# Optimization experiments

Hardware: AMD Instinct MI355X
Metric: run time of the kernel (lower is better)

The kernel has to match this reference:

```python
import math
import jax, jax.numpy as jnp
from jax import lax
import numpy as np

D_MODEL = 1024
BATCH = 8
SEQ = 4096
DEPTH = 4
DEC_BATCH = 2
DEC_SEQ = 16384

N_META = 16
GRID_W = 64
EPS = 1e-6
NEG = -1e30
S5_WIDTH = 256
S5_GROUP = 16
S5_GROUPS = S5_WIDTH // S5_GROUP
S5_STATE = 64
NA_HEADS = 8
NA_HEAD_DIM = 64
NA_WIDTH = NA_HEADS * NA_HEAD_DIM
NA_ROWS = 8
NA_COLS = 16
NA_QBLOCK = 16
NA_KBLOCK = NA_QBLOCK + NA_COLS
HG_HEADS = 4
HG_DK = 64
HG_DV = 64
HG_WIDTH = HG_HEADS * HG_DK
HG_CHUNK = 64
FFN_HIDDEN = -(-8 * D_MODEL // (3 * 256)) * 256
IN_SIZES = [S5_WIDTH, NA_WIDTH, NA_WIDTH, NA_WIDTH, HG_WIDTH, HG_WIDTH, HG_WIDTH, HG_WIDTH, HG_WIDTH, D_MODEL, D_MODEL, D_MODEL]
IN_WIDTH = sum(IN_SIZES)


def rms_norm(x, g):
    xf = x.astype(jnp.float32)
    y = xf * lax.rsqrt(jnp.mean(xf * xf, axis=-1, keepdims=True) + EPS)
    return (y * g.astype(jnp.float32)).astype(x.dtype)


def s5_scan_dir(u, a_re, a_im, log_dt, b_re, b_im, c_re, c_im, reverse):
    dt = jnp.exp(log_dt)[:, None]
    mag = jnp.exp(a_re * dt)
    lbar_re = mag * jnp.cos(a_im * dt)
    lbar_im = mag * jnp.sin(a_im * dt)
    den = a_re * a_re + a_im * a_im
    nr = lbar_re - 1.0
    ni = lbar_im
    z_re = (nr * a_re + ni * a_im) / den
    z_im = (ni * a_re - nr * a_im) / den
    bbar_re = z_re[..., None] * b_re - z_im[..., None] * b_im
    bbar_im = z_re[..., None] * b_im + z_im[..., None] * b_re
    bu_re = jnp.einsum('blgc,gpc->blgp', u, bbar_re)
    bu_im = jnp.einsum('blgc,gpc->blgp', u, bbar_im)
    lr = jnp.broadcast_to(lbar_re, bu_re.shape)
    li = jnp.broadcast_to(lbar_im, bu_re.shape)

    def combine(e1, e2):
        a1r, a1i, b1r, b1i = e1
        a2r, a2i, b2r, b2i = e2
        return (a1r * a2r - a1i * a2i, a1r * a2i + a1i * a2r,
                a2r * b1r - a2i * b1i + b2r, a2r * b1i + a2i * b1r + b2i)

    _, _, xr, xi = lax.associative_scan(combine, (lr, li, bu_re, bu_im), axis=1, reverse=reverse)
    return jnp.einsum('blgp,gcp->blgc', xr, c_re) - jnp.einsum('blgp,gcp->blgc', xi, c_im)


def s5_mixer(u, a_re, a_im, log_dt, b_re, b_im, c_re, c_im, d_skip, w_glu):
    f32 = jnp.float32
    bsz, L, _ = u.shape
    uf = u.astype(f32)
    ug = uf.reshape(bsz, L, S5_GROUPS, S5_GROUP)
    y = (s5_scan_dir(ug, a_re[0].astype(f32), a_im[0].astype(f32), log_dt[0].astype(f32), b_re[0].astype(f32),
                     b_im[0].astype(f32), c_re[0].astype(f32), c_im[0].astype(f32), False)
         + s5_scan_dir(ug, a_re[1].astype(f32), a_im[1].astype(f32), log_dt[1].astype(f32), b_re[1].astype(f32),
                       b_im[1].astype(f32), c_re[1].astype(f32), c_im[1].astype(f32), True))
    y = y.reshape(bsz, L, S5_WIDTH) + d_skip.astype(f32) * uf
    y = jax.nn.gelu(y)
    y = y * jax.nn.sigmoid(y @ w_glu.astype(f32))
    return y.astype(u.dtype)


def neighborhood_attention(q, k, v, rpb):
    bsz, L, _ = q.shape
    n_tok = L - N_META
    rows = n_tok // GRID_W
    kr = min(NA_ROWS, rows)
    scale = NA_HEAD_DIM ** -0.5
    q = q.reshape(bsz, L, NA_HEADS, NA_HEAD_DIM) * scale
    k = k.reshape(bsz, L, NA_HEADS, NA_HEAD_DIM)
    v = v.reshape(bsz, L, NA_HEADS, NA_HEAD_DIM)
    qm, km, vm = q[:, :N_META], k[:, :N_META], v[:, :N_META]
    sm = jnp.einsum('bqhd,bkhd->bhqk', qm, km).astype(jnp.float32)
    om = jnp.einsum('bhqk,bkhd->bqhd', jax.nn.softmax(sm, axis=-1).astype(v.dtype), vm)
    grid = lambda t: t[:, N_META:].reshape(bsz, rows, GRID_W, NA_HEADS, NA_HEAD_DIM)
    qg, kg, vg = grid(q), grid(k), grid(v)
    ncb = GRID_W // NA_QBLOCK
    qcols = np.arange(GRID_W).reshape(ncb, NA_QBLOCK)
    ks = np.clip(np.arange(ncb) * NA_QBLOCK - NA_COLS // 2, 0, GRID_W - NA_KBLOCK)
    kcols = ks[:, None] + np.arange(NA_KBLOCK)
    wstart = np.clip(qcols - NA_COLS // 2, 0, GRID_W - NA_COLS)
    colmask = (kcols[:, None, :] >= wstart[..., None]) & (kcols[:, None, :] < wstart[..., None] + NA_COLS)
    dcol = np.clip(kcols[:, None, :] - qcols[..., None], -(NA_COLS - 1), NA_COLS - 1) + NA_COLS - 1
    mask = np.broadcast_to(colmask[:, :, None, :], (ncb, NA_QBLOCK, kr, NA_KBLOCK)).reshape(ncb, NA_QBLOCK, kr * NA_KBLOCK)
    rpb = rpb.astype(jnp.float32)

    def row_fn(args):
        r, q_row = args
        rs = jnp.clip(r - NA_ROWS // 2, 0, rows - kr)
        k_strip = lax.dynamic_slice_in_dim(kg, rs, kr, axis=1)
        v_strip = lax.dynamic_slice_in_dim(vg, rs, kr, axis=1)
        k_blk = k_strip[:, :, kcols].transpose(0, 2, 1, 3, 4, 5).reshape(bsz, ncb, kr * NA_KBLOCK, NA_HEADS, NA_HEAD_DIM)
        v_blk = v_strip[:, :, kcols].transpose(0, 2, 1, 3, 4, 5).reshape(bsz, ncb, kr * NA_KBLOCK, NA_HEADS, NA_HEAD_DIM)
        q_blk = q_row.reshape(bsz, ncb, NA_QBLOCK, NA_HEADS, NA_HEAD_DIM)
        drow = rs + jnp.arange(kr) - r + NA_ROWS - 1
        bias = rpb[:, drow][:, :, dcol]
        bias = bias.transpose(0, 2, 3, 1, 4).reshape(NA_HEADS, ncb, NA_QBLOCK, kr * NA_KBLOCK)
        s_loc = jnp.einsum('bnqhd,bnkhd->bhnqk', q_blk, k_blk).astype(jnp.float32) + bias
        s_loc = jnp.where(mask, s_loc, NEG)
        s_meta = jnp.einsum('bnqhd,bmhd->bhnqm', q_blk, km).astype(jnp.float32)
        p = jax.nn.softmax(jnp.concatenate([s_meta, s_loc], axis=-1), axis=-1).astype(v.dtype)
        o = (jnp.einsum('bhnqm,bmhd->bnqhd', p[..., :N_META], vm)
             + jnp.einsum('bhnqk,bnkhd->bnqhd', p[..., N_META:], v_blk))
        return o.reshape(bsz, GRID_W, NA_HEADS, NA_HEAD_DIM)

    og = lax.map(row_fn, (jnp.arange(rows), qg.transpose(1, 0, 2, 3, 4)))
    og = og.transpose(1, 0, 2, 3, 4).reshape(bsz, n_tok, NA_WIDTH)
    return jnp.concatenate([om.reshape(bsz, N_META, NA_WIDTH), og], axis=1)


def chunk_recurrence(q, k, v, g):
    bsz, Lp, nh, dk = q.shape
    dv = v.shape[-1]
    nc = Lp // HG_CHUNK
    to_chunks = lambda t: t.reshape(bsz, nc, HG_CHUNK, nh, t.shape[-1]).transpose(1, 0, 3, 2, 4)
    tri = np.tril(np.ones((HG_CHUNK, HG_CHUNK), dtype=bool))[:, :, None]

    def step(S, xs):
        qc, kc, vc, gc = xs
        b = jnp.cumsum(gc, axis=2)
        o_inter = jnp.einsum('bhcd,bhde->bhce', qc * jnp.exp(b), S)
        diff = b[:, :, :, None, :] - b[:, :, None, :, :]
        decay = jnp.where(tri, jnp.exp(jnp.where(tri, diff, 0.0)), 0.0)
        att = jnp.einsum('bhid,bhjd,bhijd->bhij', qc, kc, decay)
        o_intra = jnp.einsum('bhij,bhje->bhie', att, vc)
        b_last = b[:, :, -1:, :]
        S = jnp.exp(b_last[:, :, 0, :, None]) * S + jnp.einsum('bhjd,bhje->bhde', kc * jnp.exp(b_last - b), vc)
        return S, o_inter + o_intra

    S0 = jnp.zeros((bsz, nh, dk, dv), jnp.float32)
    _, o = lax.scan(step, S0, (to_chunks(q), to_chunks(k), to_chunks(v), to_chunks(g)))
    return o.transpose(1, 0, 3, 2, 4).reshape(bsz, Lp, nh, dv)


def hgrn2_mixer(q, f_fwd, f_bwd, i, g_out, lb, onorm_g):
    f32 = jnp.float32
    bsz, L, _ = q.shape
    pad = HG_CHUNK - N_META
    heads = lambda t: jnp.pad(t.astype(f32), ((0, 0), (pad, 0), (0, 0))).reshape(bsz, L + pad, HG_HEADS, -1)
    qh = heads(jax.nn.silu(q.astype(f32)))
    vh = heads(i)
    lb = lb.astype(f32)

    def gates(f):
        ff = f.astype(f32)
        fg = lb + (1.0 - lb) * jax.nn.sigmoid(ff)
        log_f = jnp.log(fg)
        kk = (1.0 - lb) * jax.nn.sigmoid(-ff)
        return heads(kk), heads(log_f)

    kf, gf = gates(f_fwd)
    kb, gb = gates(f_bwd)
    flip = lambda t: jnp.flip(t, axis=1)
    o = chunk_recurrence(qh, kf, vh, gf) + flip(chunk_recurrence(flip(qh), flip(kb), flip(vh), flip(gb)))
    o = o[:, pad:]
    o = o * lax.rsqrt(jnp.mean(o * o, axis=-1, keepdims=True) + EPS) * onorm_g.astype(f32)
    o = o.reshape(bsz, L, HG_WIDTH) * jax.nn.silu(g_out.astype(f32))
    return o.astype(q.dtype)


def hybrid_layer(h, lb, norm1_g, w_in, s5_a_re, s5_a_im, s5_log_dt, s5_b_re, s5_b_im, s5_c_re, s5_c_im,
                 s5_d, s5_w_glu, na_rpb, hg_onorm_g, w_up_a, w_up_b, w_up_c, w_o, norm2_g,
                 w_ffn_gate, w_ffn_up, w_ffn_down):
    xn = rms_norm(h, norm1_g)
    z = xn @ w_in
    (u_a, q_b, k_b, v_b, q_c, f_cf, f_cb, i_c, g_c, gt_a, gt_b, gt_c) = jnp.split(
        z, list(np.cumsum(IN_SIZES)[:-1]), axis=-1)
    y_a = s5_mixer(u_a, s5_a_re, s5_a_im, s5_log_dt, s5_b_re, s5_b_im, s5_c_re, s5_c_im, s5_d, s5_w_glu) @ w_up_a
    y_b = neighborhood_attention(q_b, k_b, v_b, na_rpb) @ w_up_b
    y_c = hgrn2_mixer(q_c, f_cf, f_cb, i_c, g_c, lb, hg_onorm_g) @ w_up_c
    mix = jax.nn.sigmoid(gt_a) * y_a + jax.nn.sigmoid(gt_b) * y_b + jax.nn.sigmoid(gt_c) * y_c
    h = h + mix @ w_o
    hn = rms_norm(h, norm2_g)
    h = h + (jax.nn.silu(hn @ w_ffn_gate) * (hn @ w_ffn_up)) @ w_ffn_down
    return h


def trunk(x, lbs, meta_tokens, norm1_g, w_in, s5_a_re, s5_a_im, s5_log_dt, s5_b_re, s5_b_im, s5_c_re, s5_c_im,
          s5_d, s5_w_glu, na_rpb, hg_onorm_g, w_up_a, w_up_b, w_up_c, w_o, norm2_g,
          w_ffn_gate, w_ffn_up, w_ffn_down, final_norm_g):
    bsz = x.shape[0]
    meta = jnp.broadcast_to(meta_tokens[None].astype(x.dtype), (bsz, N_META, D_MODEL))
    h = jnp.concatenate([meta, x], axis=1)
    for l in range(DEPTH):
        h = hybrid_layer(h, lbs[l], norm1_g[l], w_in[l], s5_a_re[l], s5_a_im[l], s5_log_dt[l], s5_b_re[l],
                         s5_b_im[l], s5_c_re[l], s5_c_im[l], s5_d[l], s5_w_glu[l], na_rpb[l], hg_onorm_g[l],
                         w_up_a[l], w_up_b[l], w_up_c[l], w_o[l], norm2_g[l],
                         w_ffn_gate[l], w_ffn_up[l], w_ffn_down[l])
    h = rms_norm(h, final_norm_g)
# ... rest of the reference not shown
```

## Files before the change

kernel.hip:

```cpp
#include <hip/hip_runtime.h>
#include <hip/hip_cooperative_groups.h>
#include <cstdio>
#include <cstdint>
namespace cg = cooperative_groups;

#define LAS __attribute__((address_space(3)))
typedef unsigned short bf16_t;
typedef short bf16x8 __attribute__((ext_vector_type(8)));
typedef float f32x4 __attribute__((ext_vector_type(4)));
typedef unsigned u32x4 __attribute__((ext_vector_type(4)));
typedef unsigned u32x2 __attribute__((ext_vector_type(2)));

#define WAVE_SYNC() asm volatile("s_waitcnt lgkmcnt(0)" ::: "memory")
__device__ __forceinline__ int opaque_tid() { int t = threadIdx.x; asm volatile("" : "+v"(t)); return t; }

__device__ __forceinline__ unsigned f2bf(float f) { unsigned u = __builtin_bit_cast(unsigned, f); return (u + 0x7fffu + ((u >> 16) & 1u)) >> 16; }
__device__ __forceinline__ unsigned pk2(float lo, float hi) { return f2bf(lo) | (f2bf(hi) << 16); }
__device__ __forceinline__ float bf2f(bf16_t b) { return __builtin_bit_cast(float, (unsigned)b << 16); }
__device__ __forceinline__ float bflo(unsigned w) { return __builtin_bit_cast(float, w << 16); }
__device__ __forceinline__ float bfhi(unsigned w) { return __builtin_bit_cast(float, w & 0xffff0000u); }
__device__ __forceinline__ float sigm(float x) { return 1.f / (1.f + __expf(-x)); }
__device__ __forceinline__ float gelu_tanh(float y) { const float a = 0.7978845608028654f * (y + 0.044715f * y * y * y); const float th = 1.f - 2.f / (__expf(2.f * a) + 1.f); return 0.5f * y * (1.f + th); }
__device__ __forceinline__ u32x4 pack8(f32x4 a, f32x4 b) { u32x4 w; w.x = pk2(a[0], a[1]); w.y = pk2(a[2], a[3]); w.z = pk2(b[0], b[1]); w.w = pk2(b[2], b[3]); return w; }
__device__ __forceinline__ float wave_sum(float v) {
// ... 340 lines not shown
        if (r < I4) { tr_item(KAF(w_o) + (size_t)l * 1024 * 1024, 1024, 1024, (bf16_t*)(wb + W_O), nullptr, 0, scr, r, lane, valid); continue; } r -= I4;
        if (r < I5) { tr_item(KAF(w_gate) + (size_t)l * 1024 * 2816, 1024, 2816, (bf16_t*)(wb + W_GU), KAF(norm2_g) + l * 1024, 1, scr, r, lane, valid); continue; } r -= I5;
        if (r < I6) { tr_item(KAF(w_up) + (size_t)l * 1024 * 2816, 1024, 2816, (bf16_t*)(wb + W_GU), KAF(norm2_g) + l * 1024, 2, scr, r, lane, valid); continue; } r -= I6;
        if (r < I7) { tr_item(KAF(w_down) + (size_t)l * 2816 * 1024, 2816, 1024, (bf16_t*)(wb + W_DN), nullptr, 0, scr, r, lane, valid); continue; } r -= I7;
        tr_item(KAF(w_glu) + (size_t)l * 256 * 256, 256, 256, (bf16_t*)(wb + W_GLU), nullptr, 0, scr, r, lane, valid);
    }
    const int gt = blockIdx.x * 512 + tid_;
    if (gt < 2048) {
        const int dg = gt >> 6, p = gt & 63;
        const size_t pb = ((size_t)l * 32 + dg);
        const float are = KAF(a_re)[pb * 64 + p], aim = KAF(a_im)[pb * 64 + p], dt = expf(KAF(log_dt)[pb]);
        const float mag = expf(are * dt); float sn, cs; sincosf(aim * dt, &sn, &cs);
        const float lr = mag * cs, li = mag * sn;
        const float den = are * are + aim * aim, nr = lr - 1.0f, ni = li;
        const float zr = (nr * are + ni * aim) / den, zi = (ni * are - nr * aim) / den;
        float* lbar = (float*)X.lbar; float* l16 = (float*)X.l16; float* l64 = (float*)X.l64;
        lbar[gt * 2] = lr; lbar[gt * 2 + 1] = li;
        float pr = lr, pi = li;
#pragma unroll
        for (int s = 0; s < 4; ++s) { const float t = pr * pr - pi * pi; pi = 2.f * pr * pi; pr = t; }
        l16[gt * 2] = pr; l16[gt * 2 + 1] = pi;
#pragma unroll
        for (int s = 0; s < 2; ++s) { const float t = pr * pr - pi * pi; pi = 2.f * pr * pi; pr = t; }
        l64[gt * 2] = pr; l64[gt * 2 + 1] = pi;
        bf16_t* bfr = (bf16_t*)X.bfrag; bf16_t* cfr = (bf16_t*)X.cfrag;
        const int ntr = p >> 4, col = p & 15;
        for (int c = 0; c < 16; ++c) {
            const float br = KAF(b_re)[(pb * 64 + p) * 16 + c], bi = KAF(b_im)[(pb * 64 + p) * 16 + c];
            const float bbr = zr * br - zi * bi, bbi = zr * bi + zi * br;
            const int q = c >> 3, j = c & 7;
            bfr[(((size_t)dg * 8 + ntr) * 64 + col + 16 * q) * 8 + j] = (bf16_t)f2bf(bbr);
            bfr[(((size_t)dg * 8 + 4 + ntr) * 64 + col + 16 * q) * 8 + j] = (bf16_t)f2bf(bbi);
            bfr[(((size_t)dg * 8 + ntr) * 64 + col + 16 * (q + 2)) * 8 + j] = 0;
            bfr[(((size_t)dg * 8 + 4 + ntr) * 64 + col + 16 * (q + 2)) * 8 + j] = 0;
            const float cr = KAF(c_re)[(pb * 16 + c) * 64 + p], ci = KAF(c_im)[(pb * 16 + c) * 64 + p];
            { const int k = p;      cfr[(((size_t)dg * 4 + (k >> 5)) * 64 + c + 16 * ((k >> 3) & 3)) * 8 + (k & 7)] = (bf16_t)f2bf(cr); }
            { const int k = 64 + p; cfr[(((size_t)dg * 4 + (k >> 5)) * 64 + c + 16 * ((k >> 3) & 3)) * 8 + (k & 7)] = (bf16_t)f2bf(-ci); }
        }
    }
    if (gt >= 2048 && gt < 2048 + 256) {
        const int c = gt - 2048;
        const float l0 = KAF(lb_logits)[c], l1 = KAF(lb_logits)[256 + c], l2 = KAF(lb_logits)[512 + c], l3 = KAF(lb_logits)[768 + c];
        const float mx = fmaxf(fmaxf(l0, l1), fmaxf(l2, l3));
        const float e0 = expf(l0 - mx), e1 = expf(l1 - mx), e2 = expf(l2 - mx), e3 = expf(l3 - mx), inv = 1.f / (e0 + e1 + e2 + e3);
        float v = 0.f; if (l >= 1) v += e1 * inv; if (l >= 2) v += e2 * inv; if (l >= 3) v += e3 * inv;
        ((float*)X.lb)[c] = v;
    }
}

struct Grp { int g, nseq, Lr, nch, s0; };
__device__ __forceinline__ Grp make_grp(int g) { Grp r; r.g = g; r.nseq = g < 2 ? 4 : 1; r.Lr = g < 2 ? 4096 : 16384; r.nch = r.Lr / 64 + 1; r.s0 = g < 2 ? g * 4 : 8 + (g - 2); return r; }

template <bool OUT>
__device__ __forceinline__ void s5_chunk(const Ctx& X, const float* s5d, LAS float* buf, bf16_t* zc, int T, int ci, int wave, int lane) {
    const int p = lane, fr = lane & 15, fq = lane >> 4;
    for (int gi = 0; gi < 2; ++gi) {
        const int g = wave * 2 + gi;
        f32x4 yacc[2][2];
#pragma unroll
        for (int i = 0; i < 2; ++i)
#pragma unroll
            for (int j = 0; j < 2; ++j) yacc[i][j] = (f32x4){0.f, 0.f, 0.f, 0.f};
        bf16x8 ua[4];
#pragma unroll
        for (int m4 = 0; m4 < 4; ++m4) { ua[m4] = (bf16x8){0, 0, 0, 0, 0, 0, 0, 0}; if (fq < 2 && m4 * 16 < T) ua[m4] = *(const bf16x8*)(zc + (size_t)(m4 * 16 + fr) * ZW + g * 16 + fq * 8); }
#pragma unroll
        for (int dir = 0; dir < 2; ++dir) {
            const int dg = dir * 16 + g;
            bf16x8 bfr[8], cfr[4];
#pragma unroll
            for (int nt = 0; nt < 8; ++nt) bfr[nt] = *(const bf16x8*)(X.bfrag + (((size_t)dg * 8 + nt) * 64 + lane) * 8);
            if (OUT) {
#pragma unroll
                for (int ks = 0; ks < 4; ++ks) cfr[ks] = *(const bf16x8*)(X.cfrag + (((size_t)dg * 4 + ks) * 64 + lane) * 8);
            }
            const float lr = X.lbar[(dg * 64 + p) * 2], li = X.lbar[(dg * 64 + p) * 2 + 1];
            float xr = 0.f, xi = 0.f;
            float* st = X.s5s + ((size_t)ci * 2048 + dg * 64 + p) * 2;
            if (OUT) { xr = st[0]; xi = st[1]; }
#pragma unroll
            for (int sti = 0; sti < 2; ++sti) {
                const int stt = dir ? 1 - sti : sti; const int t0 = stt * 32;
                if (t0 < T) {
                    const int tn = (T - t0) < 32 ? (T - t0) : 32;
#pragma unroll
                    for (int mt = 0; mt < 2; ++mt) {
                        if (mt * 16 < tn) {
#pragma unroll
                            for (int nt = 0; nt < 8; ++nt) {
                                const f32x4 c = __builtin_amdgcn_mfma_f32_16x16x32_bf16(ua[stt * 2 + mt], bfr[nt], (f32x4){0.f, 0.f, 0.f, 0.f}, 0, 0, 0);
#pragma unroll
                                for (int r = 0; r < 4; ++r) buf[(mt * 16 + fq * 4 + r) * 132 + nt * 16 + fr] = c[r];
                            }
                        }
                    }
                    __syncthreads();
                    for (int k = 0; k < tn; ++k) {
                        const int t = dir ? (tn - 1 - k) : k;
                        const float br = buf[t * 132 + p], bi = buf[t * 132 + 64 + p];
                        const float nr = lr * xr - li * xi + br, ni = lr * xi + li * xr + bi;
                        xr = nr; xi = ni;
                        if (OUT) { buf[t * 132 + p] = xr; buf[t * 132 + 64 + p] = xi; }
                    }
                    if (OUT) {
                        __syncthreads();
#pragma unroll
                        for (int mt = 0; mt < 2; ++mt) {
                            if (mt * 16 < tn) {
#pragma unroll
                                for (int ks = 0; ks < 4; ++ks) {
                                    const LAS float* ap = buf + (mt * 16 + fr) * 132 + ks * 32 + fq * 8;
                                    const f32x4 a0 = *(const LAS f32x4*)ap, a1 = *(const LAS f32x4*)(ap + 4);
                                    const u32x4 aw = pack8(a0, a1);
                                    const bf16x8 av = __builtin_bit_cast(bf16x8, aw);
                                    yacc[stt][mt] = __builtin_amdgcn_mfma_f32_16x16x32_bf16(av, cfr[ks], yacc[stt][mt], 0, 0, 0);
                                }
                            }
                        }
                    }
                    __syncthreads();
                }
            }
            if (!OUT) { st[0] = xr; st[1] = xi; }
        }
        if (OUT) {
            const float dsk = s5d[g * 16 + fr];
            float uv[16];
#pragma unroll
            for (int q4 = 0; q4 < 4; ++q4)
#pragma unroll
                for (int r = 0; r < 4; ++r) { uv[q4 * 4 + r] = 0.f; if (q4 * 16 < T) uv[q4 * 4 + r] = bf2f(zc[(size_t)(q4 * 16 + fq * 4 + r) * ZW + g * 16 + fr]); }
#pragma unroll
            for (int stt = 0; stt < 2; ++stt)
#pragma unroll
                for (int mt = 0; mt < 2; ++mt) {
                    if (stt * 32 + mt * 16 < T) {
#pragma unroll
                        for (int r = 0; r < 4; ++r) {
                            const int t = stt * 32 + mt * 16 + fq * 4 + r;
                            const float y = gelu_tanh(yacc[stt][mt][r] + dsk * uv[(stt * 2 + mt) * 4 + r]);
                            zc[(size_t)t * ZW + 512 + g * 16 + fr] = (bf16_t)f2bf(y);
                        }
                    }
                }
        }
    }
}

__device__ __forceinline__ void s5_passB(const Ctx& X, const Grp& gp, int gtid, int GT) {
    const int n = gp.nseq * 2048;
    for (int e = gtid; e < n; e += GT) {
        const int sl = e >> 11, r = e & 2047, dir = r >> 10;
        const float l16r = X.l16[r * 2], l16i = X.l16[r * 2 + 1], l64r = X.l64[r * 2], l64i = X.l64[r * 2 + 1];
        float sr = 0.f, si = 0.f;
        for (int k0 = 0; k0 < gp.nch; k0 += 8) {
            float er[8], ei[8];
#pragma unroll
            for (int j = 0; j < 8; ++j) { const int k = k0 + j; if (k < gp.nch) { const int c = dir ? gp.nch - 1 - k : k; const float* pp = X.s5s + ((size_t)(sl * gp.nch + c) * 2048 + r) * 2; er[j] = pp[0]; ei[j] = pp[1]; } else { er[j] = 0.f; ei[j] = 0.f; } }
#pragma unroll
            for (int j = 0; j < 8; ++j) { const int k = k0 + j; if (k < gp.nch) { const int c = dir ? gp.nch - 1 - k : k; float* pp = X.s5s + ((size_t)(sl * gp.nch + c) * 2048 + r) * 2; pp[0] = sr; pp[1] = si;
                    const float pr = c == 0 ? l16r : l64r, pi = c == 0 ? l16i : l64i;
                    const float nr = pr * sr - pi * si + er[j], ni = pr * si + pi * sr + ei[j]; sr = nr; si = ni; } }
        }
    }
}

typedef short v4i16_t __attribute__((ext_vector_type(4)));
__device__ __forceinline__ v4i16_t vtr16(const LAS unsigned char* p) { return __builtin_amdgcn_ds_read_tr16_b64_v4i16((LAS v4i16_t*)p); }
template <bool OUT>
__device__ __forceinline__ void hg_chunk(const Ctx& X, LAS float* gt, LAS bf16_t* ot, const bf16_t* zc, int T, int ci, int wave, int lane) {
    const int h = wave >> 1, dir = wave & 1;
    float S[64];
    float* U = X.hgu + ((size_t)ci * 8 + wave) * 4096;
    if (OUT) {
#pragma unroll
        for (int d = 0; d < 64; ++d) S[d] = U[d * 64 + lane];
    } else {
#pragma unroll
        for (int d = 0; d < 64; ++d) S[d] = 0.f;
    }
    const float lbv = X.lb[h * 64 + lane], oml = 1.f - lbv; float P = 1.f;
    const int fcol = (dir ? 2304 : 2048) + h * 64 + lane, qcol = 1792 + h * 64 + lane, vcol = 2560 + h * 64 + lane;
    const int ns8 = T >> 3;
    bf16_t rq[8], rf[8], rv[8];
    {
        const int sb0 = dir ? (ns8 - 1) : 0;
#pragma unroll
        for (int j = 0; j < 8; ++j) { const bf16_t* zr = zc + (size_t)(sb0 * 8 + j) * ZW; rq[j] = zr[qcol]; rf[j] = zr[fcol]; rv[j] = zr[vcol]; }
    }
#pragma unroll 1
    for (int s8 = 0; s8 < ns8; ++s8) {
        const int sb = dir ? (ns8 - 1 - s8) : s8;
#pragma unroll
        for (int j = 0; j < 8; ++j) {
            const float q = bf2f(rq[j]), ff = bf2f(rf[j]);
            const float sg = sigm(ff), fg = lbv + oml * sg, kk = oml * (1.f - sg);
            gt[j * 256 + lane] = fg; gt[j * 256 + 64 + lane] = kk; gt[j * 256 + 128 + lane] = q * sigm(q); gt[j * 256 + 192 + lane] = bf2f(rv[j]);
            P *= fg;
        }
        __syncthreads();
        if (s8 + 1 < ns8) {
            const int sbn = dir ? (ns8 - 2 - s8) : s8 + 1;
#pragma unroll
            for (int j = 0; j < 8; ++j) { const bf16_t* zr = zc + (size_t)(sbn * 8 + j) * ZW; rq[j] = zr[qcol]; rf[j] = zr[fcol]; rv[j] = zr[vcol]; }
        }
#pragma unroll 1
        for (int jj = 0; jj < 8; ++jj) {
            const int j = dir ? 7 - jj : jj;
            const LAS float* gj = gt + j * 256;
            const float v = gj[192 + lane];
            float o = 0.f;
#pragma unroll
            for (int d4 = 0; d4 < 16; ++d4) {
                const f32x4 f4 = *(const LAS f32x4*)(gj + d4 * 4), k4 = *(const LAS f32x4*)(gj + 64 + d4 * 4);
#pragma unroll
                for (int i = 0; i < 4; ++i) S[d4 * 4 + i] = f4[i] * S[d4 * 4 + i] + k4[i] * v;
                if (OUT) { const f32x4 q4 = *(const LAS f32x4*)(gj + 128 + d4 * 4);
#pragma unroll
                    for (int i = 0; i < 4; ++i) o += S[d4 * 4 + i] * q4[i]; }
                if ((d4 & 3) == 3) __builtin_amdgcn_sched_barrier(0);
            }
            if (OUT) ot[(sb * 8 + j) * 64 + lane] = (bf16_t)f2bf(o);
        }
        __syncthreads();
    }
    if (!OUT) {
#pragma unroll
        for (int d = 0; d < 64; ++d) U[d * 64 + lane] = S[d];
        X.hgp[((size_t)ci * 8 + wave) * 64 + lane] = P;
    }
}

__device__ __forceinline__ void hg_passA_mfma(const Ctx& X, LAS unsigned char* wl, const bf16_t* zc, int T, int ci, int wave, int lane) {
    const int h = wave >> 1, dir = wave & 1, fq = lane >> 4, l16 = lane & 15, r8 = lane >> 3, pc = lane & 7;
    LAS unsigned char* kl = wl; LAS unsigned char* vl = wl + 4608;
    const float lbv = X.lb[h * 64 + lane], oml = 1.f - lbv;
    const int fcol = (dir ? 2304 : 2048) + h * 64 + lane, vcolb = 2560 + h * 64 + pc * 8;
    f32x4 acc[4][4];
#pragma unroll
    for (int a = 0; a < 4; ++a)
#pragma unroll
        for (int b = 0; b < 4; ++b) acc[a][b] = (f32x4){0.f, 0.f, 0.f, 0.f};
    float run = 1.f;
    const int nh = (T + 31) >> 5;
#pragma unroll 1
    for (int hh = 0; hh < nh; ++hh) {
        const int hb = dir ? hh : (nh - 1 - hh); const int t0 = hb * 32; const int tn = (T - t0) < 32 ? (T - t0) : 32;
        u32x4 vr[4];
#pragma unroll
        for (int i = 0; i < 4; ++i) { const int rr = i * 8 + r8; vr[i] = (u32x4){0u, 0u, 0u, 0u}; if (rr < tn) vr[i] = *(const u32x4*)(zc + (size_t)(t0 + rr) * ZW + vcolb); }
        __syncthreads();
#pragma unroll 1
        for (int bt = 0; bt < 2; ++bt) {
            const int j0 = (dir ? bt : 1 - bt) * 16;
            bf16_t rf[16];
#pragma unroll
            for (int j = 0; j < 16; ++j) { rf[j] = 0; if (j0 + j < tn) rf[j] = zc[(size_t)(t0 + j0 + j) * ZW + fcol]; }
#pragma unroll
            for (int jj = 0; jj < 16; ++jj) {
                const int jl = dir ? jj : 15 - jj; const int j = j0 + jl;
                float kh = 0.f;
                if (j < tn) { const float sg = sigm(bf2f(dir ? rf[jj] : rf[15 - jj])); kh = oml * (1.f - sg) * run; run *= lbv + oml * sg; }
                *(LAS bf16_t*)(kl + j * 144 + lane * 2) = (bf16_t)f2bf(kh);
            }
        }
#pragma unroll
        for (int i = 0; i < 4; ++i) *(LAS u32x4*)(vl + (i * 8 + r8) * 144 + pc * 16) = vr[i];
        __syncthreads();
        const int roff = (4 * fq + (l16 >> 2)) * 144 + (4 * (l16 & 3)) * 2;
        bf16x8 af[4];
#pragma unroll
        for (int mt = 0; mt < 4; ++mt) { const v4i16_t ta = vtr16(kl + roff + mt * 32), tb = vtr16(kl + roff + 16 * 144 + mt * 32); af[mt] = (bf16x8){ta[0], ta[1], ta[2], ta[3], tb[0], tb[1], tb[2], tb[3]}; }
#pragma unroll
        for (int nt = 0; nt < 4; ++nt) {
            const v4i16_t ta = vtr16(vl + roff + nt * 32), tb = vtr16(vl + roff + 16 * 144 + nt * 32);
            const bf16x8 bfv = (bf16x8){ta[0], ta[1], ta[2], ta[3], tb[0], tb[1], tb[2], tb[3]};
#pragma unroll
            for (int mt = 0; mt < 4; ++mt) acc[mt][nt] = __builtin_amdgcn_mfma_f32_16x16x32_bf16(af[mt], bfv, acc[mt][nt], 0, 0, 0);
        }
    }
    float* U = X.hgu + ((size_t)ci * 8 + wave) * 4096 + (4 * fq) * 64 + l16;
#pragma unroll
    for (int mt = 0; mt < 4; ++mt) {
#pragma unroll
        for (int r = 0; r < 4; ++r)
#pragma unroll
            for (int nt = 0; nt < 4; ++nt) U[(16 * mt + r) * 64 + 16 * nt] = acc[mt][nt][r];
        __builtin_amdgcn_sched_barrier(0);
    }
    X.hgp[((size_t)ci * 8 + wave) * 64 + lane] = run;
}

__device__ __forceinline__ void hg_passC_mfma(const Ctx& X, LAS unsigned char* wl, LAS bf16_t* ot, const bf16_t* zc, int T, int ci, int wave, int lane) {
    const int h = wave >> 1, dir = wave & 1, fq = lane >> 4, l16 = lane & 15, r8 = lane >> 3, pc = lane & 7;
    LAS unsigned char* ql = wl; LAS unsigned char* kl = wl + 2304; LAS unsigned char* vl = wl + 4608; LAS float* pl = (LAS float*)(wl + 6912);
    const float lbv = X.lb[h * 64 + lane], oml = 1.f - lbv;
    const int fcol = (dir ? 2304 : 2048) + h * 64 + lane, qcol = 1792 + h * 64 + lane, vcolb = 2560 + h * 64 + pc * 8;
    f32x4 sa[4][4];
    {
        const float* U = X.hgu + ((size_t)ci * 8 + wave) * 4096 + (4 * fq) * 64 + l16;
#pragma unroll
        for (int mt = 0; mt < 4; ++mt) {
#pragma unroll
            for (int r = 0; r < 4; ++r)
#pragma unroll
                for (int nt = 0; nt < 4; ++nt) sa[mt][nt][r] = U[(16 * mt + r) * 64 + 16 * nt];
            __builtin_amdgcn_sched_barrier(0);
        }
    }
    const int nsc = T >> 4;
#pragma unroll 1
    for (int sc = 0; sc < nsc; ++sc) {
        const int I = dir ? (nsc - 1 - sc) : sc;
        bf16_t rq[16], rf[16];
#pragma unroll
// ... 226 lines not shown
#define XB_SPIN(cond, bar) do { unsigned _sp = 0; while (cond) { __builtin_amdgcn_s_sleep(1); \
    if ((++_sp & 255u) == 0u) { if (xb_ld(&(bar)[XB_TMO])) break; if (_sp > XB_SPIN_CAP) { atomicAdd(&(bar)[XB_TMO], 1u); break; } } } } while (0)
__device__ __forceinline__ void xcd_barrier_complete(unsigned* bar, unsigned x, unsigned& nloc, unsigned& nx) {
    const unsigned G = gridDim.x * gridDim.y * gridDim.z;
    unsigned sum, cnt, mine, sp = 0u;
    for (;;) {
        sum = 0u; cnt = 0u; mine = 0u;
#pragma unroll
        for (unsigned j = 0; j < 16; ++j) { const unsigned c = xb_ld(&bar[XB_XCNT(j)]); sum += c; cnt += (c > 0u) ? 1u : 0u; mine = (j == x) ? c : mine; }
        if (sum == G) break;
        __builtin_amdgcn_s_sleep(1);
        if ((++sp & 255u) == 0u) { if (xb_ld(&bar[XB_TMO])) break; if (sp > XB_SPIN_CAP) { atomicAdd(&bar[XB_TMO], 1u); break; } }
    }
    nloc = mine > 0u ? mine : 1u; nx = cnt > 0u ? cnt : 1u;
}
__device__ __forceinline__ void xcd_barrier(unsigned* bar, volatile LAS unsigned* st) {
    asm volatile("s_waitcnt vmcnt(0)" ::: "memory");
    __syncthreads();
    if (threadIdx.x == 0) {
        const unsigned x = xb_xcc_id();
        __builtin_amdgcn_s_waitcnt(0);
        unsigned nloc = st[0], nx = st[1];
        if (nloc == 0u) { xcd_barrier_complete(bar, x, nloc, nx); st[0] = nloc; st[1] = nx; }
        const unsigned old = xb_add(&bar[XB_XSUB(x)], 1u);
        const unsigned gen = old / nloc;
        if (old + 1u == (gen + 1u) * nloc) {
            __builtin_amdgcn_fence(__ATOMIC_RELEASE, "agent");
            asm volatile("s_waitcnt vmcnt(0)" ::: "memory");
            const unsigned og = xb_add(&bar[XB_TOP], 1u);
            const unsigned tg = og / nx;
            if (og + 1u == (tg + 1u) * nx) xb_add(&bar[XB_TOPGEN], 1u);
            else XB_SPIN(xb_ld(&bar[XB_TOPGEN]) == tg, bar);
            __builtin_amdgcn_fence(__ATOMIC_ACQUIRE, "agent");
            xb_add(&bar[XB_XGEN(x)], 1u);
            asm volatile("s_waitcnt vmcnt(0)" ::: "memory");
        } else {
            XB_SPIN(xb_ld(&bar[XB_XGEN(x)]) == gen, bar);
            __builtin_amdgcn_fence(__ATOMIC_ACQUIRE, "agent");
            asm volatile("s_waitcnt vmcnt(0)" ::: "memory");
        }
    }
    __syncthreads();
}
#define GRID_SYNC() xcd_barrier((unsigned*)(KA(ws) + WS_CTL), (volatile LAS unsigned*)(lds + LDS_ST_OFF))
__device__ __forceinline__ Ctx make_ctx(unsigned char* ws) {
    Ctx X;
    X.hb = (bf16_t*)(ws + WS_HB); X.ssq = (float*)(ws + WS_SSQ); X.z = (bf16_t*)(ws + WS_Z); X.yb = (bf16_t*)(ws + WS_YB); X.vt = (bf16_t*)(ws + WS_VT);
    X.hgu = (float*)(ws + WS_HGU); X.hgp = (float*)(ws + WS_HGP); X.s5s = (float*)(ws + WS_S5S); X.w = (bf16_t*)(ws + WS_W);
    X.lbar = (const float*)(ws + WS_TAB + T_LBAR); X.l16 = (const float*)(ws + WS_TAB + T_L16); X.l64 = (const float*)(ws + WS_TAB + T_L64);
    X.bfrag = (const bf16_t*)(ws + WS_TAB + T_BFRAG); X.cfrag = (const bf16_t*)(ws + WS_TAB + T_CFRAG); X.lb = (const float*)(ws + WS_TAB + T_LB);
    X.mh = (float*)(ws + WS_META + M_H); X.mhb = (bf16_t*)(ws + WS_META + M_HB); X.mssq = (float*)(ws + WS_META + M_SSQ); X.mz = (bf16_t*)(ws + WS_META + M_Z);
    X.myb = (bf16_t*)(ws + WS_META + M_YB); X.mvt = (bf16_t*)(ws + WS_META + M_VT); X.mact = (bf16_t*)(ws + WS_META + M_ACT);
    return X;
}

__device__ __forceinline__ bool make_job(unsigned char* ws, float* out, int l, int g, int ph, int j, pg8::Gemm& gm, pg8::UberEpi& ep) {
    const bool mchain = (g == 3) && (l < NLAYER - 1);
    int njobs = 1; bool meta = false; int sub = j;
    if (ph == 0) { njobs = (g == 0) ? 2 : 1; meta = (j == 1); }
    else if (ph == 4) { njobs = (g == 3) ? 2 : 1; meta = (j == 1); }
    else if (ph == 5) { njobs = mchain ? 6 : 3; meta = (j >= 3); sub = j % 3; }
    else { njobs = mchain ? 2 : 1; meta = (j == 1); }
    if (j >= njobs) return false;
    unsigned char* wb = ws + WS_W;
    const size_t r0 = (size_t)g * RG;
    unsigned char* mb = ws + WS_META;
    bf16_t* z = meta ? (bf16_t*)(mb + M_Z) : (bf16_t*)(ws + WS_Z);
    bf16_t* hb = meta ? (bf16_t*)(mb + M_HB) : (bf16_t*)(ws + WS_HB) + r0 * DM;
    float* ssq = meta ? (float*)(mb + M_SSQ) : (float*)(ws + WS_SSQ) + r0 * 4;
    float* h = meta ? (float*)(mb + M_H) : out + r0 * DM;
    bf16_t* yb = meta ? (bf16_t*)(mb + M_YB) : (bf16_t*)(ws + WS_YB);
    bf16_t* vt = meta ? (bf16_t*)(mb + M_VT) : (bf16_t*)(ws + WS_VT);
    bf16_t* act = meta ? (bf16_t*)(mb + M_ACT) : (bf16_t*)(ws + WS_Z);
    gm.M = meta ? 256 : RG;
    ep.i0 = 0; ep.p0 = nullptr; ep.p1 = nullptr; ep.p2 = nullptr;
    if (ph == 0) { gm.A = hb; gm.lda = DM; gm.Bt = (const bf16_t*)(wb + W_IN); gm.N = ZN; gm.K = DM; ep.mode = 0; ep.p0 = (unsigned char*)z; ep.p1 = (unsigned char*)ssq; ep.p2 = (unsigned char*)vt; ep.i0 = meta ? 256 : VTLD; }
    else if (ph == 4) { gm.A = z + 512; gm.lda = ZW; gm.Bt = (const bf16_t*)(wb + W_GLU); gm.N = 256; gm.K = 256; ep.mode = 1; ep.p0 = (unsigned char*)z; }
    else if (ph == 5) {
        gm.N = DM; ep.p0 = (unsigned char*)z;
        if (sub == 0) { gm.A = yb; gm.lda = 512; gm.Bt = (const bf16_t*)(wb + W_UPB); gm.K = 512; ep.mode = 2; ep.i0 = 4096; }
        else if (sub == 1) { gm.A = z + 256; gm.lda = ZW; gm.Bt = (const bf16_t*)(wb + W_UPC); gm.K = 256; ep.mode = 3; ep.i0 = 5120; }
        else { gm.A = z; gm.lda = ZW; gm.Bt = (const bf16_t*)(wb + W_UPA); gm.K = 256; ep.mode = 3; ep.i0 = 3072; }
    }
    else if (ph == 6) { gm.A = z + 1024; gm.lda = ZW; gm.Bt = (const bf16_t*)(wb + W_O); gm.N = DM; gm.K = DM; ep.mode = 4; ep.p0 = (unsigned char*)h; ep.p1 = (unsigned char*)hb; ep.p2 = (unsigned char*)ssq; }
    else if (ph == 7) { gm.A = hb; gm.lda = DM; gm.Bt = (const bf16_t*)(wb + W_GU); gm.N = 2 * FFH; gm.K = DM; ep.mode = 5; ep.p0 = (unsigned char*)act; ep.p1 = (unsigned char*)ssq; }
    else { gm.A = act; gm.lda = FFH; gm.Bt = (const bf16_t*)(wb + W_DN); gm.N = DM; gm.K = FFH; ep.mode = 4; ep.p0 = (unsigned char*)h; ep.p1 = (unsigned char*)hb; ep.p2 = (unsigned char*)ssq; }
    return true;
}

__device__ __forceinline__ void prologue(int G) {
    const int tid_ = opaque_tid(); const int lane = tid_ & 63, gw = blockIdx.x * 8 + __builtin_amdgcn_readfirstlane(tid_ >> 6), NGW = G * 8;
    const Ctx X = make_ctx(((unsigned char*)KA(ws)));
    for (int row = gw; row < RMAIN + 256; row += NGW) {
        const bool ismeta = row >= RMAIN; const int mr = row - RMAIN;
        const float* src = ismeta ? (mr < 160 ? KAF(meta_tokens) + (size_t)(mr & 15) * DM : nullptr) : (row < 32768 ? KAF(x_prompt) + (size_t)row * DM : KAF(x_sample) + (size_t)(row - 32768) * DM);
        float* hd = ismeta ? X.mh + (size_t)mr * DM : ((float*)KA(out)) + (size_t)row * DM;
        bf16_t* hbd = ismeta ? X.mhb + (size_t)mr * DM : X.hb + (size_t)row * DM;
        float* sq = ismeta ? X.mssq + (size_t)mr * 4 : X.ssq + (size_t)row * 4;
        float ss = 0.f;
#pragma unroll
        for (int j = 0; j < 4; ++j) {
            f32x4 v = (f32x4){0.f, 0.f, 0.f, 0.f}; if (src) v = *(const f32x4*)(src + j * 256 + lane * 4);
            *(f32x4*)(hd + j * 256 + lane * 4) = v;
            *(u32x2*)(hbd + j * 256 + lane * 4) = (u32x2){pk2(v[0], v[1]), pk2(v[2], v[3])};
            ss += (v[0] * v[0] + v[1] * v[1]) + (v[2] * v[2] + v[3] * v[3]);
        }
        ss = wave_sum(ss);
        if (lane < 4) sq[lane] = lane == 0 ? ss : 0.f;
    }
}

__device__ __forceinline__ void mixer_phase_A(int l, int g, LAS unsigned char* lds, int G, int bid) {
    const int tid_ = opaque_tid(); const int lane = tid_ & 63, wave = __builtin_amdgcn_readfirstlane(tid_ >> 6);
    const Ctx X = make_ctx(((unsigned char*)KA(ws))); const Grp gp = make_grp(g);
    const float* rpb = KAF(rpb) + (size_t)l * 8 * 15 * 31; const float* s5d = KAF(s5_d) + l * 256;
    const int nna = gp.nseq * (gp.Lr / 16), nmq = gp.nseq, nct = gp.nseq * (gp.nch - 1);
    const int ntask = nna + nmq + 2 * nct;
    const bool xmap = (nna % 256 == 0) && ((volatile LAS unsigned*)(lds + LDS_ST_OFF))[4] != 0u;
    if (xmap) {
        const int xcc = (int)((volatile LAS unsigned*)(lds + LDS_ST_OFF))[2], xrk = (int)((volatile LAS unsigned*)(lds + LDS_ST_OFF))[3];
        const int per = gp.Lr / 16, nx = nna / 8, rounds = nna / 256;
        for (int i = 0; i < rounds; ++i) { const int t = xcc * nx + xrk + 32 * i; na_task(X, rpb, gp, t / per, t % per, false, wave, lane, lds + wave * 9216); }
    }
    for (int t = bid + (xmap ? nna : 0); t < ntask; t += G) {
        __syncthreads();
        if (t < nna) { const int per = gp.Lr / 16; na_task(X, rpb, gp, t / per, t % per, false, wave, lane, lds + wave * 9216); }
        else if (t < nna + nmq) { na_task(X, rpb, gp, t - nna, 0, true, wave, lane, lds + wave * 9216); }
        else {
            const int u = t - nna - nmq; const bool isS5 = u < nct; const int v = isS5 ? u : u - nct;
            const int sl = v / (gp.nch - 1), c1 = v % (gp.nch - 1) + 1;
            for (int c = (c1 == 1 ? 0 : c1); c <= c1; ++c) {
                __syncthreads();
                const int ci = sl * gp.nch + c; const int T = c == 0 ? 16 : 64;
                bf16_t* zc = c == 0 ? X.mz + (size_t)((gp.s0 + sl) * 16) * ZW : X.z + ((size_t)sl * gp.Lr + 64 * (c - 1)) * ZW;
                if (isS5) s5_chunk<false>(X, s5d, (LAS float*)(lds + wave * 16896), zc, T, ci, wave, lane);
                else hg_passA_mfma(X, lds + wave * 9216, zc, T, ci, wave, lane);
            }
        }
    }
}

__device__ __forceinline__ void mixer_phase_C(int l, int g, LAS unsigned char* lds, int G, int bid) {
    const int tid_ = opaque_tid(); const int lane = tid_ & 63, wave = __builtin_amdgcn_readfirstlane(tid_ >> 6);
    const Ctx X = make_ctx(((unsigned char*)KA(ws))); const Grp gp = make_grp(g);
    const float* s5d = KAF(s5_d) + l * 256; const float* ong = KAF(onorm_g) + l * 64;
    const int nct = gp.nseq * (gp.nch - 1);
    for (int t = bid; t < 2 * nct; t += G) {
        const bool isS5 = t < nct; const int v = isS5 ? t : t - nct;
        const int sl = v / (gp.nch - 1), c1 = v % (gp.nch - 1) + 1;
        for (int c = (c1 == 1 ? 0 : c1); c <= c1; ++c) {
            __syncthreads();
            const int ci = sl * gp.nch + c; const int T = c == 0 ? 16 : 64;
            bf16_t* zc = c == 0 ? X.mz + (size_t)((gp.s0 + sl) * 16) * ZW : X.z + ((size_t)sl * gp.Lr + 64 * (c - 1)) * ZW;
            if (isS5) s5_chunk<true>(X, s5d, (LAS float*)(lds + wave * 16896), zc, T, ci, wave, lane);
            else {
                hg_passC_mfma(X, lds + wave * 7168, (LAS bf16_t*)(lds + 65536 + wave * 8192), zc, T, ci, wave, lane);
                __syncthreads();
                const int h = wave >> 1, half = wave & 1;
                const LAS bf16_t* of = (const LAS bf16_t*)(lds + 65536 + (2 * h) * 8192); const LAS bf16_t* ob = (const LAS bf16_t*)(lds + 65536 + (2 * h + 1) * 8192);
                const float gn = ong[lane];
                const int tt0 = half * (T / 2);
                float gov[32];
#pragma unroll
                for (int i = 0; i < 32; ++i) { gov[i] = 0.f; if (i < T / 2) gov[i] = bf2f(zc[(size_t)(tt0 + i) * ZW + 2816 + h * 64 + lane]); }
#pragma unroll
                for (int i = 0; i < 32; ++i) {
                    if (i < T / 2) {
                        const int tt = tt0 + i;
                        const float o = bf2f(of[tt * 64 + lane]) + bf2f(ob[tt * 64 + lane]);
                        const float ms = wave_sum(o * o) * (1.0f / 64.0f);
                        const float go = gov[i];
                        zc[(size_t)tt * ZW + 256 + h * 64 + lane] = (bf16_t)f2bf(o * rsqrtf(ms + 1e-6f) * gn * (go * sigm(go)));
                    }
                }
            }
        }
    }
}

__global__ void __launch_bounds__(512, 2) fwd_kernel(Args a) {
    extern __shared__ __attribute__((aligned(16))) unsigned char lds_raw[];
    LAS unsigned char* lds = (LAS unsigned char*)lds_raw;
    const int G = gridDim.x, bid = blockIdx.x;

    if (threadIdx.x < 2) ((volatile LAS unsigned*)(lds + LDS_ST_OFF))[threadIdx.x] = 0u;
    if (threadIdx.x == 0) { const unsigned xc = xb_xcc_id(); const unsigned rk = xb_add((unsigned*)(KA(ws) + WS_CTL) + XB_XCNT(xc), 1u);
        ((volatile LAS unsigned*)(lds + LDS_ST_OFF))[2] = xc; ((volatile LAS unsigned*)(lds + LDS_ST_OFF))[3] = rk; }
    __syncthreads();
    prologue(G);

    for (int l = 0; l < NLAYER; ++l) {
        __syncthreads();
        { const Ctx X = make_ctx(((unsigned char*)KA(ws))); prep_layer(X, l, lds, G); }
        if (l == 0) { asm volatile("s_waitcnt vmcnt(0)" ::: "memory"); __syncthreads(); cg::this_grid().sync(); }
        GRID_SYNC();
        if (l == 0) {
            if (threadIdx.x == 0) { unsigned* bar = (unsigned*)(KA(ws) + WS_CTL); bool ok = (G == 256);
                for (int j = 0; j < 16; ++j) { const unsigned c = xb_ld(&bar[XB_XCNT(j)]); ok = ok && (c == (j < 8 ? 32u : 0u)); }
                ((volatile LAS unsigned*)(lds + LDS_ST_OFF))[4] = ok ? 1u : 0u; }
            __syncthreads();
        }
        for (int g = 0; g < 4; ++g) {
            for (int ph = 0; ph < 9; ++ph) {
                if (ph == 1) mixer_phase_A(l, g, lds, G, bid);
                else if (ph == 2) { const Ctx X = make_ctx(((unsigned char*)KA(ws))); const Grp gp = make_grp(g); const int gtid = bid * 512 + opaque_tid(), GT = G * 512; s5_passB(X, gp, gtid, GT); hg_passB(X, gp, GT - 1 - gtid, GT); }
                else if (ph == 3) mixer_phase_C(l, g, lds, G, bid);
                else {
                    for (int j = 0; j < 6; ++j) {
                        pg8::Gemm gm; pg8::UberEpi ep;
                        if (!make_job(((unsigned char*)KA(ws)), ((float*)KA(out)), l, g, ph, j, gm, ep)) break;
                        pg8::StaticOrder SO; SO.init(gm.M, gm.N, G, bid);
                        pg8::gemm_phase(lds, gm, SO, ep);
                    }
                }
                GRID_SYNC();
            }
        }
    }
    {
        const float* ssq = (const float*)(((unsigned char*)KA(ws)) + WS_SSQ);
        const int tid_ = opaque_tid(); const int lane = tid_ & 63, wave = __builtin_amdgcn_readfirstlane(tid_ >> 6);
        for (int row = bid * 8 + wave; row < RMAIN; row += G * 8) {
            const float rs = pg8::row_rstd(ssq, row);
            float* hp = ((float*)KA(out)) + (size_t)row * DM;
#pragma unroll
            for (int j = 0; j < 4; ++j) {
                f32x4 v = *(const f32x4*)(hp + j * 256 + lane * 4); const f32x4 gv = *(const f32x4*)(KAF(final_g) + j * 256 + lane * 4);
                v = v * rs * gv; *(f32x4*)(hp + j * 256 + lane * 4) = v;
            }
        }
    }
}

extern "C" void kernel_launch(void* const* d_in, const int* in_sizes, int n_in, void* d_out, int out_size, void* d_ws, size_t ws_size, hipStream_t stream) {
    static int grid = 0;
    if (grid == 0) {
        int dev = 0, cus = 0, per_cu = 0;
        (void)hipGetDevice(&dev);
        (void)hipDeviceGetAttribute(&cus, hipDeviceAttributeMultiprocessorCount, dev);
        (void)hipFuncSetAttribute((const void*)fwd_kernel, hipFuncAttributeMaxDynamicSharedMemorySize, LDS_BYTES);
        (void)hipOccupancyMaxActiveBlocksPerMultiprocessor(&per_cu, (const void*)fwd_kernel, 512, LDS_BYTES);
        (void)hipGetLastError();
        if (ws_size < WS_TOTAL) fprintf(stderr, "kernel_launch: workspace too small: %zu < %zu\n", ws_size, (size_t)WS_TOTAL);
        grid = cus > 0 ? cus : 256;
    }
    (void)hipMemsetAsync((char*)d_ws + WS_CTL, 0, CTL_BYTES, stream);
    Args a{};
    const float** pp = (const float**)&a;
    for (int i = 0; i < 26; ++i) pp[i] = (const float*)d_in[i];
    a.out = (float*)d_out; a.ws = (unsigned char*)d_ws;
    void* args[] = {&a};
    hipError_t e = hipLaunchCooperativeKernel((const void*)fwd_kernel, dim3(grid), dim3(512), args, LDS_BYTES, stream);
    if (e != hipSuccess) fprintf(stderr, "cooperative launch failed: %s\n", hipGetErrorString(e));
}
```

Baseline: 16.91 ms.

## Fuse S5 GLU gating GEMM into mixer phase C and pipeline passB loads

Moves the S5 GLU projection (a 256x256 MFMA GEMM plus sigmoid gating) into the per-chunk S5 work of mixer phase C and skips the separate GEMM phase 4, which removes one grid-wide sync per group per layer. The S5 pass-B sequential scan now double-buffers its chunk-state loads, prefetching the next 8 chunks while processing the current 8. The trade-off is that the GLU weights are re-read per chunk, and the fused GEMM runs as small per-chunk tiles instead of one large tiled GEMM.

```diff
diff --git a/kernel.hip b/kernel.hip
--- a/kernel.hip
+++ b/kernel.hip
@@ -516,15 +516,25 @@
     for (int e = gtid; e < n; e += GT) {
         const int sl = e >> 11, r = e & 2047, dir = r >> 10;
         const float l16r = X.l16[r * 2], l16i = X.l16[r * 2 + 1], l64r = X.l64[r * 2], l64i = X.l64[r * 2 + 1];
+        float* base = X.s5s + ((size_t)(sl * gp.nch) * 2048 + r) * 2; const long cstep = dir ? -4096 : 4096; float* first = dir ? base + (size_t)(gp.nch - 1) * 4096 : base;
         float sr = 0.f, si = 0.f;
-        for (int k0 = 0; k0 < gp.nch; k0 += 8) {
-            float er[8], ei[8];
-#pragma unroll
-            for (int j = 0; j < 8; ++j) { const int k = k0 + j; if (k < gp.nch) { const int c = dir ? gp.nch - 1 - k : k; const float* pp = X.s5s + ((size_t)(sl * gp.nch + c) * 2048 + r) * 2; er[j] = pp[0]; ei[j] = pp[1]; } else { er[j] = 0.f; ei[j] = 0.f; } }
-#pragma unroll
-            for (int j = 0; j < 8; ++j) { const int k = k0 + j; if (k < gp.nch) { const int c = dir ? gp.nch - 1 - k : k; float* pp = X.s5s + ((size_t)(sl * gp.nch + c) * 2048 + r) * 2; pp[0] = sr; pp[1] = si;
-                    const float pr = c == 0 ? l16r : l64r, pi = c == 0 ? l16i : l64i;
-                    const float nr = pr * sr - pi * si + er[j], ni = pr * si + pi * sr + ei[j]; sr = nr; si = ni; } }
+        float er[2][8], ei[2][8];
+#pragma unroll
+        for (int j = 0; j < 8; ++j) { er[0][j] = 0.f; ei[0][j] = 0.f; if (j < gp.nch) { const float* pp = first + (long)j * cstep; er[0][j] = pp[0]; ei[0][j] = pp[1]; } }
+        for (int k0 = 0; k0 < gp.nch; k0 += 16) {
+#pragma unroll
+            for (int hb = 0; hb < 2; ++hb) {
+                const int kb = k0 + hb * 8;
+                if (kb < gp.nch) {
+#pragma unroll
+                    for (int j = 0; j < 8; ++j) { const int k = kb + 8 + j; er[1 - hb][j] = 0.f; ei[1 - hb][j] = 0.f; if (k < gp.nch) { const float* pp = first + (long)k * cstep; er[1 - hb][j] = pp[0]; ei[1 - hb][j] = pp[1]; } }
+#pragma unroll
+                    for (int j = 0; j < 8; ++j) { const int k = kb + j; if (k < gp.nch) { float* pp = first + (long)k * cstep; pp[0] = sr; pp[1] = si;
+                            const int c = dir ? gp.nch - 1 - k : k;
+                            const float pr = c == 0 ? l16r : l64r, pi = c == 0 ? l16i : l64i;
+                            const float nr = pr * sr - pi * si + er[hb][j], ni = pr * si + pi * sr + ei[hb][j]; sr = nr; si = ni; } }
+                }
+            }
         }
     }
 }
@@ -1057,7 +1067,47 @@
             __syncthreads();
             const int ci = sl * gp.nch + c; const int T = c == 0 ? 16 : 64;
             bf16_t* zc = c == 0 ? X.mz + (size_t)((gp.s0 + sl) * 16) * ZW : X.z + ((size_t)sl * gp.Lr + 64 * (c - 1)) * ZW;
-            if (isS5) s5_chunk<true>(X, s5d, (LAS float*)(lds + wave * 16896), zc, T, ci, wave, lane);
+            if (isS5) {
+                s5_chunk<true>(X, s5d, (LAS float*)(lds + wave * 16896), zc, T, ci, wave, lane);
+                asm volatile("s_waitcnt vmcnt(0)" ::: "memory");
+                __syncthreads();
+                const int fr = lane & 15, fq = lane >> 4;
+                const bf16_t* wg = (const bf16_t*)((const unsigned char*)X.w + W_GLU);
+                const int n0 = wave * 32;
+                f32x4 ga[4][2];
+#pragma unroll
+                for (int a = 0; a < 4; ++a)
+#pragma unroll
+                    for (int b = 0; b < 2; ++b) ga[a][b] = (f32x4){0.f, 0.f, 0.f, 0.f};
+#pragma unroll 2
+                for (int ks = 0; ks < 8; ++ks) {
+                    bf16x8 bw[2];
+#pragma unroll
+                    for (int n2 = 0; n2 < 2; ++n2) bw[n2] = *(const bf16x8*)(wg + (size_t)(n0 + n2 * 16 + fr) * 256 + ks * 32 + fq * 8);
+#pragma unroll
+                    for (int mt = 0; mt < 4; ++mt) {
+                        if (mt * 16 < T) {
+                            const bf16x8 af = *(const bf16x8*)(zc + (size_t)(mt * 16 + fr) * ZW + 512 + ks * 32 + fq * 8);
+#pragma unroll
+                            for (int n2 = 0; n2 < 2; ++n2) ga[mt][n2] = __builtin_amdgcn_mfma_f32_16x16x32_bf16(af, bw[n2], ga[mt][n2], 0, 0, 0);
+                        }
+                    }
+                }
+#pragma unroll
+                for (int mt = 0; mt < 4; ++mt) {
+                    if (mt * 16 < T) {
+                        float yy[2][4];
+#pragma unroll
+                        for (int n2 = 0; n2 < 2; ++n2)
+#pragma unroll
+                            for (int r = 0; r < 4; ++r) yy[n2][r] = bf2f(zc[(size_t)(mt * 16 + 4 * fq + r) * ZW + 512 + n0 + n2 * 16 + fr]);
+#pragma unroll
+                        for (int n2 = 0; n2 < 2; ++n2)
+#pragma unroll
+                            for (int r = 0; r < 4; ++r) zc[(size_t)(mt * 16 + 4 * fq + r) * ZW + n0 + n2 * 16 + fr] = (bf16_t)f2bf(yy[n2][r] * sigm(ga[mt][n2][r]));
+                    }
+                }
+            }
             else {
                 hg_passC_mfma(X, lds + wave * 7168, (LAS bf16_t*)(lds + 65536 + wave * 8192), zc, T, ci, wave, lane);
                 __syncthreads();
@@ -1107,6 +1157,7 @@
         }
         for (int g = 0; g < 4; ++g) {
             for (int ph = 0; ph < 9; ++ph) {
+                if (ph == 4) continue;
                 if (ph == 1) mixer_phase_A(l, g, lds, G, bid);
                 else if (ph == 2) { const Ctx X = make_ctx(((unsigned char*)KA(ws))); const Grp gp = make_grp(g); const int gtid = bid * 512 + opaque_tid(), GT = G * 512; s5_passB(X, gp, gtid, GT); hg_passB(X, gp, GT - 1 - gtid, GT); }
                 else if (ph == 3) mixer_phase_C(l, g, lds, G, bid);
```

New measurement: 16.52 ms. 2.3% less time.
